# Performance work log

Measured on AMD Instinct MI355X. Metric: run time of the kernel, lower is better.

Reference implementation:

```python
import math
import jax, jax.numpy as jnp
from jax import lax


D_MODEL = 1024
BATCH = 8
SEQ = 2048
DEPTH = 1
DEC_BATCH = 128
DEC_SEQ = 4
PAST_LEN = 16384

D_SSM = D_MODEL
SSM_HEAD_DIM = 64
SSM_HEADS = D_SSM // SSM_HEAD_DIM
SSM_GROUPS = 2
SSM_STATE = 128
SSM_CONV = 4
SSM_CHUNK = 128
D_XBC = D_SSM + 2 * SSM_GROUPS * SSM_STATE
D_POOL = D_MODEL
POOL_WINDOWS = (2, 4, 8, 16)
POOL_GROUPS = len(POOL_WINDOWS)
POOL_GROUP_DIM = D_POOL // POOL_GROUPS
POOL_HIST = max(POOL_WINDOWS) - 1
D_MIX = D_SSM + D_POOL
D_IN_PROJ = D_SSM + D_XBC + SSM_HEADS + D_POOL
N_MEM = 256
MEM_HEADS = 4
MEM_HEAD_DIM = D_MODEL // MEM_HEADS
D_FF = 2816
FFN_CONV = 3
EPS = 1e-6


def rmsnorm(x, g):
    xf = x.astype(jnp.float32)
    y = xf * lax.rsqrt(jnp.mean(xf * xf, axis=-1, keepdims=True) + EPS)
    return (y * g.astype(jnp.float32)).astype(x.dtype)


def gated_group_rmsnorm(y, z, g):
    shp = y.shape
    t = (y * jax.nn.silu(z)).astype(jnp.float32).reshape(shp[:-1] + (SSM_GROUPS, shp[-1] // SSM_GROUPS))
    t = t * lax.rsqrt(jnp.mean(t * t, axis=-1, keepdims=True) + EPS)
    return (t.reshape(shp) * g.astype(jnp.float32)).astype(y.dtype)


def causal_dwconv(prev, x, w, b):
    width = w.shape[0]
    seqlen = x.shape[1]
    ext = jnp.concatenate([prev, x], axis=1)
    y = b + sum(ext[:, k:k + seqlen] * w[k] for k in range(width))
    return y, ext[:, ext.shape[1] - (width - 1):]


def ssd_chunked(x, dt, a, b_in, c_in, h0):
    bsz, seqlen, n_heads, hd = x.shape
    n_groups, n_state = b_in.shape[2], b_in.shape[3]
    rep = n_heads // n_groups
    q = min(SSM_CHUNK, seqlen)
    nc = -(-seqlen // q)
    pad = nc * q - seqlen
    f32 = jnp.float32

    def chunked(t):
        t = jnp.pad(t.astype(f32), [(0, 0), (0, pad)] + [(0, 0)] * (t.ndim - 2))
        return t.reshape((bsz, nc, q) + t.shape[2:])

    xdt = chunked(x * dt[..., None]).reshape(bsz, nc, q, n_groups, rep, hd)
    da = chunked(dt * a).reshape(bsz, nc, q, n_groups, rep)
    bc = chunked(b_in)
    cc = chunked(c_in)
    acs = jnp.cumsum(da, axis=2)
    seg = acs[:, :, :, None] - acs[:, :, None, :]
    causal = jnp.tril(jnp.ones((q, q), dtype=bool))[None, None, :, :, None, None]
    decay = jnp.where(causal, jnp.exp(jnp.where(causal, seg, 0.0)), 0.0)
    cb = jnp.einsum('bclgn,bcsgn->bclsg', cc, bc)
    y_diag = jnp.einsum('bclsg,bclsgr,bcsgrp->bclgrp', cb, decay, xdt)
    decay_end = jnp.exp(acs[:, :, -1:] - acs)
    chunk_states = jnp.einsum('bcsgn,bcsgr,bcsgrp->bcgrpn', bc, decay_end, xdt)
    chunk_decay = jnp.exp(acs[:, :, -1])

    def step(h, inp):
        s, dcy = inp
        return h * dcy[..., None, None] + s, h

    h_init = h0.astype(f32).reshape(bsz, n_groups, rep, hd, n_state)
    h_final, h_prev = lax.scan(step, h_init, (jnp.moveaxis(chunk_states, 1, 0), jnp.moveaxis(chunk_decay, 1, 0)))
    h_prev = jnp.moveaxis(h_prev, 0, 1)
    y_off = jnp.einsum('bclgn,bcgrpn,bclgr->bclgrp', cc, h_prev, jnp.exp(acs))
    y = (y_diag + y_off).reshape(bsz, nc * q, n_heads, hd)[:, :seqlen]
    return y.astype(x.dtype), h_final.reshape(bsz, n_heads, hd, n_state).astype(h0.dtype)


def multiscale_pool(prev, v, start):
    seqlen = v.shape[1]
    ext = jnp.concatenate([prev, v], axis=1)
    cs = jnp.pad(jnp.cumsum(ext.astype(jnp.float32), axis=1), [(0, 0), (1, 0), (0, 0)])
    pos = start + jnp.arange(seqlen)
    e = POOL_HIST + 1
    outs = []
    for gi, w in enumerate(POOL_WINDOWS):
        lo, hi = gi * POOL_GROUP_DIM, (gi + 1) * POOL_GROUP_DIM
        win = cs[:, e:e + seqlen, lo:hi] - cs[:, e - w:e - w + seqlen, lo:hi]
        cnt = jnp.minimum(pos + 1, w).astype(jnp.float32)[None, :, None]
        outs.append(win / cnt)
    pooled = jnp.concatenate(outs, axis=-1) - v.astype(jnp.float32)
    return pooled.astype(v.dtype), ext[:, ext.shape[1] - POOL_HIST:]


def memory_kv(mem, norm_memkv, w_mk, w_mv):
    bsz = mem.shape[0]
    hm = rmsnorm(mem, norm_memkv)
    k = (hm @ w_mk).reshape(bsz, N_MEM, MEM_HEADS, MEM_HEAD_DIM)
    v = (hm @ w_mv).reshape(bsz, N_MEM, MEM_HEADS, MEM_HEAD_DIM)
    return k, v


def hybrid_layer(x, mem_k, mem_v, ssm_h, conv_buf, pool_buf, ffn_buf, start,
                 norm_mix, w_in, ssm_conv_w, ssm_conv_b, ssm_dt_bias, ssm_a_log, ssm_d, ssm_norm,
                 w_pool, pool_scale, w_out, norm_mem, w_mq, w_mo,
                 norm_ffn, w_up, ffn_conv_w, ffn_conv_b, w_down):
    bsz, seqlen, _ = x.shape
    f32 = jnp.float32
    h = rmsnorm(x, norm_mix)
    proj = h @ w_in
    z, xbc, dt_raw, v_pool = jnp.split(proj, [D_SSM, D_SSM + D_XBC, D_SSM + D_XBC + SSM_HEADS], axis=-1)
    xbc, conv_new = causal_dwconv(conv_buf, xbc, ssm_conv_w, ssm_conv_b)
    xbc = jax.nn.silu(xbc)
    xs, b_ssm, c_ssm = jnp.split(xbc, [D_SSM, D_SSM + SSM_GROUPS * SSM_STATE], axis=-1)
    xs = xs.reshape(bsz, seqlen, SSM_HEADS, SSM_HEAD_DIM)
    dt = jax.nn.softplus((dt_raw + ssm_dt_bias).astype(f32))
    a = -jnp.exp(ssm_a_log.astype(f32))
    y, ssm_new = ssd_chunked(xs, dt, a,
                             b_ssm.reshape(bsz, seqlen, SSM_GROUPS, SSM_STATE),
                             c_ssm.reshape(bsz, seqlen, SSM_GROUPS, SSM_STATE), ssm_h)
    y = y + xs * ssm_d[:, None]
    y = gated_group_rmsnorm(y.reshape(bsz, seqlen, D_SSM), z, ssm_norm)
    pooled, pool_new = multiscale_pool(pool_buf, v_pool, start)
    pooled = jnp.einsum('blgc,gcd->blgd', pooled.reshape(bsz, seqlen, POOL_GROUPS, POOL_GROUP_DIM), w_pool)
    pooled = pooled.reshape(bsz, seqlen, D_POOL) * pool_scale
    x = x + jnp.concatenate([y, pooled], axis=-1) @ w_out
    h = rmsnorm(x, norm_mem)
    qm = (h @ w_mq).reshape(bsz, seqlen, MEM_HEADS, MEM_HEAD_DIM)
    s = jnp.einsum('blhd,bmhd->bhlm', qm, mem_k).astype(f32) * (MEM_HEAD_DIM ** -0.5)
    pr = jax.nn.softmax(s, axis=-1).astype(x.dtype)
    o = jnp.einsum('bhlm,bmhd->blhd', pr, mem_v).reshape(bsz, seqlen, D_MODEL)
    x = x + o @ w_mo
    h = rmsnorm(x, norm_ffn)
    u = h @ w_up
    u, ffn_new = causal_dwconv(ffn_buf, u, ffn_conv_w, ffn_conv_b)
    g, val = jnp.split(u, [D_FF], axis=-1)
    x = x + (jax.nn.silu(g) * val) @ w_down
    return x, ssm_new, conv_new, pool_new, ffn_new


def setup_inputs(seed: int = 0) -> dict:
    key = jax.random.key(seed)
    ks = iter(jax.random.split(key, 48))
    f32 = jnp.float32

    def nrm(shape, scale):
        return jax.random.normal(next(ks), shape, f32) * scale

    def gain(shape):
        return 1.0 + nrm(shape, 0.02)

    dt0 = jnp.exp(jax.random.uniform(next(ks), (DEPTH, SSM_HEADS), f32)
                  * (math.log(0.1) - math.log(0.001)) + math.log(0.001))
    dt_bias = dt0 + jnp.log(-jnp.expm1(-dt0))
    a_log = jnp.log(jax.random.uniform(next(ks), (DEPTH, SSM_HEADS), f32, 1.0, 16.0))
    return {
        'x_prompt': nrm((BATCH, SEQ, D_MODEL), 1.0),
        'x_sample': nrm((DEC_BATCH, DEC_SEQ, D_MODEL), 1.0),
        'mem_prompt': nrm((BATCH, N_MEM, D_MODEL), 1.0),
        'state_ssm': nrm((DEPTH, DEC_BATCH, SSM_HEADS, SSM_HEAD_DIM, SSM_STATE), 0.1),
        'state_ssm_conv': nrm((DEPTH, DEC_BATCH, SSM_CONV - 1, D_XBC), 1.0),
        'state_pool': nrm((DEPTH, DEC_BATCH, POOL_HIST, D_POOL), 1.0),
        'state_ffn_conv': nrm((DEPTH, DEC_BATCH, FFN_CONV - 1, 2 * D_FF), 1.0),
        'cache_mem_k': nrm((DEPTH, DEC_BATCH, N_MEM, MEM_HEADS, MEM_HEAD_DIM), 1.0),
        'cache_mem_v': nrm((DEPTH, DEC_BATCH, N_MEM, MEM_HEADS, MEM_HEAD_DIM), 1.0),
        'norm_mix': gain((DEPTH, D_MODEL)),
        'w_in': nrm((DEPTH, D_MODEL, D_IN_PROJ), D_MODEL ** -0.5),
        'ssm_conv_w': nrm((DEPTH, SSM_CONV, D_XBC), 0.5),
        'ssm_conv_b': nrm((DEPTH, D_XBC), 0.02),
        'ssm_dt_bias': dt_bias,
        'ssm_a_log': a_log,
        'ssm_d': 1.0 + nrm((DEPTH, SSM_HEADS), 0.1),
        'ssm_norm': gain((DEPTH, D_SSM)),
        'w_pool': nrm((DEPTH, POOL_GROUPS, POOL_GROUP_DIM, POOL_GROUP_DIM), POOL_GROUP_DIM ** -0.5),
        'pool_scale': 1.0 + nrm((DEPTH, D_POOL), 0.1),
        'w_out': nrm((DEPTH, D_MIX, D_MODEL), D_MIX ** -0.5),
        'norm_mem': gain((DEPTH, D_MODEL)),
        'norm_memkv': gain((DEPTH, D_MODEL)),
        'w_mq': nrm((DEPTH, D_MODEL, D_MODEL), D_MODEL ** -0.5),
        'w_mk': nrm((DEPTH, D_MODEL, D_MODEL), D_MODEL ** -0.5),
        'w_mv': nrm((DEPTH, D_MODEL, D_MODEL), D_MODEL ** -0.5),
        'w_mo': nrm((DEPTH, D_MODEL, D_MODEL), D_MODEL ** -0.5),
        'norm_ffn': gain((DEPTH, D_MODEL)),
        'w_up': nrm((DEPTH, D_MODEL, 2 * D_FF), D_MODEL ** -0.5),
        'ffn_conv_w': nrm((DEPTH, FFN_CONV, 2 * D_FF), 0.5),
        'ffn_conv_b': nrm((DEPTH, 2 * D_FF), 0.02),
        'w_down': nrm((DEPTH, D_FF, D_MODEL), D_FF ** -0.5),
        'final_norm': gain((D_MODEL,)),
    }


def reference(x_prompt, x_sample, mem_prompt, state_ssm, state_ssm_conv, state_pool, state_ffn_conv,
              cache_mem_k, cache_mem_v,
              norm_mix, w_in, ssm_conv_w, ssm_conv_b, ssm_dt_bias, ssm_a_log, ssm_d, ssm_norm,
              w_pool, pool_scale, w_out, norm_mem, norm_memkv, w_mq, w_mk, w_mv, w_mo,
              norm_ffn, w_up, ffn_conv_w, ffn_conv_b, w_down, final_norm):
    layer_params = [norm_mix, w_in, ssm_conv_w, ssm_conv_b, ssm_dt_bias, ssm_a_log, ssm_d, ssm_norm,
                    w_pool, pool_scale, w_out, norm_mem, w_mq, w_mo,
# ... rest of the reference not shown
```

## Files before the change

kernel.hip:

```cpp
#include <hip/hip_runtime.h>
#include <hip/hip_cooperative_groups.h>
#include <cstdio>
namespace cg = cooperative_groups;

typedef unsigned short bf16_t;
typedef short bf16x8 __attribute__((ext_vector_type(8)));
typedef short s16x4 __attribute__((ext_vector_type(4)));
typedef float f32x4 __attribute__((ext_vector_type(4)));
typedef unsigned u32x4 __attribute__((ext_vector_type(4)));
typedef unsigned u32x2 __attribute__((ext_vector_type(2)));
#define LDSB __attribute__((address_space(3)))

constexpr int TP = 16384, TS = 512, TT = TP + TS;
constexpr int NTHR = 512;
constexpr int LDS_BYTES = 139264 + 256;
constexpr float EPS = 1e-6f;
#ifndef PHASE_MASK
#define PHASE_MASK 0xFFFF
#endif
#ifndef REPEAT_MASK
#define REPEAT_MASK 0
#endif
#ifndef PROBE3
#define PROBE3 0
// ... 7 lines not shown
constexpr size_t O_SSMP = O_YS + (size_t)TS * 1024;
constexpr size_t O_SSMS = O_SSMP + (size_t)8 * 16 * 64 * 128;
constexpr size_t O_CONVP = O_SSMS + (size_t)128 * 16 * 64 * 128;
constexpr size_t O_CONVS = O_CONVP + (size_t)8 * 3 * 1536;
constexpr size_t O_POOLP = O_CONVS + (size_t)128 * 3 * 1536;
constexpr size_t O_POOLS = O_POOLP + (size_t)8 * 15 * 1024;
constexpr size_t O_FFNP = O_POOLS + (size_t)128 * 15 * 1024;
constexpr size_t O_FFNS = O_FFNP + (size_t)8 * 2 * 5632;
constexpr size_t O_MK = O_FFNS + (size_t)128 * 2 * 5632;
constexpr size_t O_MV = O_MK + (size_t)8 * 256 * 1024;

constexpr size_t W_WIN = 0;
constexpr size_t W_WPOOL = W_WIN + (size_t)3584 * 1024 * 2;
constexpr size_t W_WOUT = W_WPOOL + (size_t)4 * 256 * 256 * 2;
constexpr size_t W_WMQ = W_WOUT + (size_t)1024 * 2048 * 2;
constexpr size_t W_WMK = W_WMQ + (size_t)1024 * 1024 * 2;
constexpr size_t W_WMV = W_WMK + (size_t)1024 * 1024 * 2;
constexpr size_t W_WMO = W_WMV + (size_t)1024 * 1024 * 2;
constexpr size_t W_WUP = W_WMO + (size_t)1024 * 1024 * 2;
constexpr size_t W_WDOWN = W_WUP + (size_t)5632 * 1024 * 2;
constexpr size_t W_H = W_WDOWN + (size_t)1024 * 2816 * 2;
constexpr size_t W_HM = W_H + (size_t)TT * 1024 * 2;
constexpr size_t W_KB = W_HM + (size_t)2048 * 1024 * 2;
constexpr size_t W_VT = W_KB + (size_t)2048 * 1024 * 2;
constexpr size_t W_DT = W_VT + (size_t)2048 * 1024 * 2;
constexpr size_t W_XRES = W_DT + (size_t)TT * 16 * 4;
constexpr size_t W_ARENA = W_XRES + (size_t)TT * 1024 * 4;
constexpr size_t W_Z = W_ARENA;
constexpr size_t W_PROJ2 = W_Z + (size_t)TT * 1024 * 2;
constexpr size_t W_XACT = W_PROJ2 + (size_t)TT * 2560 * 2;
constexpr size_t W_POOLED = W_XACT + (size_t)TT * 1536 * 2;
constexpr size_t W_Y = W_POOLED + (size_t)TT * 1024 * 2;
constexpr size_t W_MIX = W_Y + (size_t)TT * 1024 * 2;
constexpr size_t W_END_A = W_MIX + (size_t)TT * 2048 * 2;
constexpr size_t W_Q = W_PROJ2;
constexpr size_t W_P = W_Q + (size_t)TT * 1024 * 2;
constexpr size_t W_O = W_P + (size_t)TP * 1024 * 2;
constexpr size_t W_U = W_ARENA;
constexpr size_t W_ACT = W_U + (size_t)TT * 5632 * 2;
constexpr size_t W_END_C = W_ACT + (size_t)TT * 2816 * 2;
constexpr size_t W_BAR = W_END_A;
constexpr size_t W_SS1 = W_BAR + 16384;
constexpr size_t W_SS2 = W_SS1 + (size_t)TT * 4;
constexpr size_t W_SS3 = W_SS2 + (size_t)TT * 4;
constexpr size_t W_WLO = W_SS3 + (size_t)TT * 4;
constexpr size_t W_TOTAL = W_WLO + (size_t)1024 * 1024 * 2;
static_assert(W_O + (size_t)TT * 1024 * 2 <= W_POOLED, "era B overflow");
static_assert(W_END_C <= W_END_A, "era C overflow");

struct Params {
    const float *x_prompt, *x_sample, *mem_prompt, *state_ssm, *state_conv, *state_pool, *state_ffn, *cache_k, *cache_v;
    const float *norm_mix, *w_in, *conv_w, *conv_b, *dt_bias, *a_log, *ssm_d, *ssm_norm, *w_pool, *pool_scale, *w_out;
    const float *norm_mem, *norm_memkv, *w_mq, *w_mk, *w_mv, *w_mo, *norm_ffn, *w_up, *ffn_w, *ffn_b, *w_down, *final_norm;
    float* out;
    char* ws;
    int ph_lo, ph_hi;
};

typedef const __attribute__((address_space(4))) Params* PP;

__device__ __forceinline__ unsigned pk2(float lo, float hi) { unsigned r; asm("v_cvt_pk_bf16_f32 %0, %1, %2" : "=v"(r) : "v"(lo), "v"(hi)); return r; }
__device__ __forceinline__ bf16_t f2bf(float f) { return (bf16_t)(pk2(f, 0.f) & 0xffffu); }
__device__ __forceinline__ float bf2f(bf16_t b) { return __uint_as_float(((unsigned)b) << 16); }
__device__ __forceinline__ float bflo(unsigned u) { return __uint_as_float(u << 16); }
__device__ __forceinline__ float bfhi(unsigned u) { return __uint_as_float(u & 0xffff0000u); }
__device__ __forceinline__ void unpack8(u32x4 v, float (&f)[8]) {
    f[0] = bflo(v.x); f[1] = bfhi(v.x); f[2] = bflo(v.y); f[3] = bfhi(v.y); f[4] = bflo(v.z); f[5] = bfhi(v.z); f[6] = bflo(v.w); f[7] = bfhi(v.w);
}
__device__ __forceinline__ u32x4 pack8(const float (&f)[8]) { u32x4 r; r.x = pk2(f[0], f[1]); r.y = pk2(f[2], f[3]); r.z = pk2(f[4], f[5]); r.w = pk2(f[6], f[7]); return r; }
__device__ __forceinline__ float wave_sum(float v) {
#pragma unroll
    for (int o = 1; o < 64; o <<= 1) v += __shfl_xor(v, o);
    return v;
}
__device__ __forceinline__ float wave_max(float v) {
#pragma unroll
    for (int o = 1; o < 64; o <<= 1) v = fmaxf(v, __shfl_xor(v, o));
    return v;
}
__device__ __forceinline__ float silu_f(float x) { return x / (1.0f + __expf(-x)); }

constexpr int HTB = 128 * 64 * 2;
__device__ __forceinline__ int lds_byte(int r, int c) { const int st = (r >> 4) * 2 + (c >> 5), rr = r & 15, cc = c & 31, ob = rr * 64 + cc * 2; return st * 1024 + (ob ^ (((ob >> 9) & 1) << 5)); }
__device__ __forceinline__ void stage_rc(int b, int& R, int& C) { const int st = b / 1024, sb = b % 1024, swz = sb ^ (((sb >> 9) & 1) << 5); R = (st >> 1) * 16 + swz / 64; C = (st & 1) * 32 + (swz % 64) / 2; }

enum { E_PROJ = 0, E_MEMKV, E_POOL, E_OUT, E_Q, E_QK, E_PV, E_MO, E_UP, E_DOWN, E_FOLD };

template <int EK>
__device__ __forceinline__ float epi_apply(PP P, int row, int col, f32x4 v) {
    char* ws = P->ws;
    if constexpr (EK == E_PROJ) {
        u32x2 o; o.x = pk2(v[0], v[1]); o.y = pk2(v[2], v[3]);
        if (col < 1024) *(u32x2*)((bf16_t*)(ws + W_Z) + (size_t)row * 1024 + col) = o;
        else *(u32x2*)((bf16_t*)(ws + W_PROJ2) + (size_t)row * 2560 + (col - 1024)) = o;
    } else if constexpr (EK == E_MEMKV) {
        if (col < 1024) {
            *(f32x4*)(P->out + O_MK + (size_t)row * 1024 + col) = v;
            u32x2 o; o.x = pk2(v[0], v[1]); o.y = pk2(v[2], v[3]);
            *(u32x2*)((bf16_t*)(ws + W_KB) + (size_t)row * 1024 + col) = o;
        } else {
            const int c = col - 1024;
            *(f32x4*)(P->out + O_MV + (size_t)row * 1024 + c) = v;
            const int b = row >> 8, m = row & 255, hh = c >> 8, d = c & 255;
            bf16_t* vt = (bf16_t*)(ws + W_VT) + ((size_t)(b * 4 + hh) * 256 + d) * 256 + m;
#pragma unroll
            for (int j = 0; j < 4; ++j) vt[j * 256] = f2bf(v[j]);
        }
    } else if constexpr (EK == E_POOL) {
        const f32x4 sc = *(const f32x4*)(P->pool_scale + col);
        u32x2 o; o.x = pk2(v[0] * sc[0], v[1] * sc[1]); o.y = pk2(v[2] * sc[2], v[3] * sc[3]);
        *(u32x2*)((bf16_t*)(ws + W_MIX) + (size_t)row * 2048 + 1024 + col) = o;
    } else if constexpr (EK == E_OUT) {
        const float* xin = row < TP ? P->x_prompt + (size_t)row * 1024 : P->x_sample + (size_t)(row - TP) * 1024;
        const f32x4 x = *(const f32x4*)(xin + col) + v;
        u32x2 o; o.x = pk2(x[0], x[1]); o.y = pk2(x[2], x[3]);
        *(u32x2*)((bf16_t*)(ws + W_H) + (size_t)row * 1024 + col) = o;
        return (x[0] * x[0] + x[1] * x[1]) + (x[2] * x[2] + x[3] * x[3]);
    } else if constexpr (EK == E_Q) {
        u32x2 o; o.x = pk2(v[0], v[1]); o.y = pk2(v[2], v[3]);
        *(u32x2*)((bf16_t*)(ws + W_Q) + (size_t)row * 1024 + col) = o;
    } else if constexpr (EK == E_PV) {
        u32x2 o; o.x = pk2(v[0], v[1]); o.y = pk2(v[2], v[3]);
        *(u32x2*)((bf16_t*)(ws + W_O) + (size_t)row * 1024 + col) = o;
    } else if constexpr (EK == E_MO || EK == E_DOWN) {
        u32x2* hp = (u32x2*)((bf16_t*)(ws + W_H) + (size_t)row * 1024 + col);
        const u32x2 hv = *hp;
        const f32x4 x = (f32x4){bflo(hv.x), bfhi(hv.x), bflo(hv.y), bfhi(hv.y)} + v;
        u32x2 o; o.x = pk2(x[0], x[1]); o.y = pk2(x[2], x[3]);
        *hp = o;
        return (x[0] * x[0] + x[1] * x[1]) + (x[2] * x[2] + x[3] * x[3]);
    } else if constexpr (EK == E_UP) {
        u32x2 o; o.x = pk2(v[0], v[1]); o.y = pk2(v[2], v[3]);
        *(u32x2*)((bf16_t*)(ws + W_U) + (size_t)row * 5632 + col) = o;
    }
    return 0.f;
}
template <int EK>
__device__ __forceinline__ float epi_rowscale(PP P, int row) {
    if constexpr (EK == E_Q) return rsqrtf(((const float*)(P->ws + W_SS1))[row] * (1.0f / 1024.0f) + EPS) * 0.0625f;
    else if constexpr (EK == E_UP) return rsqrtf(((const float*)(P->ws + W_SS2))[row] * (1.0f / 1024.0f) + EPS);
    else return 1.0f;
}
__device__ __forceinline__ float epi_apply_rt(PP P, int ekind, int row, int col, f32x4 v) {
    switch (ekind) {
    case E_FOLD: { u32x2 o; o.x = pk2(v[0], v[1]); o.y = pk2(v[2], v[3]); *(u32x2*)((bf16_t*)(P->ws + W_WOUT) + (size_t)row * 2048 + 1024 + col) = o; return 0.f; }
    case E_OUT: return epi_apply<E_OUT>(P, row, col, v);
    case E_Q: return epi_apply<E_Q>(P, row, col, v * epi_rowscale<E_Q>(P, row));
    case E_MO: return epi_apply<E_MO>(P, row, col, v);
    default: return epi_apply<E_DOWN>(P, row, col, v);
    }
}
template <int EK>
__device__ __forceinline__ void epi_loop(PP P, const f32x4 (&acc)[2][2][4][2], int rbase, int cbase, int fq) {
#pragma unroll
    for (int ai = 0; ai < 2; ++ai)
#pragma unroll
        for (int m = 0; m < 4; ++m) {
            const int row = rbase + ai * 128 + m * 16;
            const float rs = epi_rowscale<EK>(P, row);
            float ss = 0.f;
#pragma unroll
            for (int bj = 0; bj < 2; ++bj)
#pragma unroll
                for (int n = 0; n < 2; ++n) {
                    if constexpr (EK == E_Q || EK == E_UP) ss += epi_apply<EK>(P, row, cbase + bj * 128 + n * 16, acc[ai][bj][m][n] * rs);
                    else ss += epi_apply<EK>(P, row, cbase + bj * 128 + n * 16, acc[ai][bj][m][n]);
                }
            if constexpr (EK == E_OUT || EK == E_MO || EK == E_DOWN) {
                ss += __shfl_xor(ss, 16); ss += __shfl_xor(ss, 32);
                if (fq == 0) unsafeAtomicAdd((float*)(P->ws + (EK == E_OUT ? W_SS1 : EK == E_MO ? W_SS2 : W_SS3)) + row, ss);
            }
        }
}

struct PhaseCfg { const char* A; const char* B; int lda, ldb, K, nbig, nsmall, ncol64, ekind; };
__device__ __forceinline__ PhaseCfg phase_cfg(PP P, int gp) {
    const char* ws = P->ws; PhaseCfg c;
    switch (gp) {
    case 1:  c.A = ws + W_H;      c.B = ws + W_WIN;   c.lda = 1024; c.ldb = 1024; c.K = 1024; c.nbig = 66 * 14 + 64; c.nsmall = 512; c.ncol64 = 16; c.ekind = E_PROJ; break;
    case 3:  c.A = ws + W_POOLED; c.B = ws + W_WPOOL; c.lda = 1024; c.ldb = 256;  c.K = 256;  c.nbig = 256; c.nsmall = 256; c.ncol64 = 16; c.ekind = E_POOL; break;
    case 5:  c.A = ws + W_MIX;    c.B = ws + W_WOUT;  c.lda = 2048; c.ldb = 2048; c.K = 2048; c.nbig = 256; c.nsmall = 256; c.ncol64 = 16; c.ekind = E_OUT; break;
    case 7:  c.A = ws + W_H;      c.B = ws + W_WMQ;   c.lda = 1024; c.ldb = 1024; c.K = 1024; c.nbig = 256; c.nsmall = 256; c.ncol64 = 16; c.ekind = E_Q; break;
    case 8:  c.A = ws + W_Q;      c.B = ws + W_KB;    c.lda = 1024; c.ldb = 1024; c.K = 256;  c.nbig = 256; c.nsmall = 0;   c.ncol64 = 16; c.ekind = E_QK; break;
    case 9:  c.A = ws + W_P;      c.B = ws + W_VT;    c.lda = 1024; c.ldb = 256;  c.K = 256;  c.nbig = 256; c.nsmall = 0;   c.ncol64 = 16; c.ekind = E_PV; break;
    case 10: c.A = ws + W_O;      c.B = ws + W_WMO;   c.lda = 1024; c.ldb = 1024; c.K = 1024; c.nbig = 256; c.nsmall = 256; c.ncol64 = 16; c.ekind = E_MO; break;
    case 12: c.A = ws + W_H;      c.B = ws + W_WUP;   c.lda = 1024; c.ldb = 1024; c.K = 1024; c.nbig = 66 * 22; c.nsmall = 0; c.ncol64 = 88; c.ekind = E_UP; break;
    default: c.A = ws + W_ACT;    c.B = ws + W_WDOWN; c.lda = 2816; c.ldb = 2816; c.K = 2816; c.nbig = 256; c.nsmall = 256; c.ncol64 = 16; c.ekind = E_DOWN; break;
    }
    return c;
}
struct UnitD { const char* A; const char* B; int row0, col0, ekind; };
__device__ __forceinline__ void map_unit(int L, int nM, int nN, int& pm, int& pn) {
    const int nwg = nM * nN, q = nwg >> 3, r = nwg & 7, xcd = L & 7, off = L >> 3;
    const int wgid = (xcd < r ? xcd * (q + 1) : r * (q + 1) + (xcd - r) * q) + off;
    const int nig = 8 * nN, gid = wgid / nig, fm = gid * 8, gsz = (nM - fm) < 8 ? (nM - fm) : 8;
    const int w = wgid - gid * nig;
    pm = fm + w % gsz; pn = w / gsz;
}
__device__ __forceinline__ UnitD unit_decode(PP P, const PhaseCfg& c, int gp, int L) {
    UnitD d; d.ekind = c.ekind;
    int pm, pn;
    switch (gp) {
    case 1:
        if (L < 924) { map_unit(L, 66, 14, pm, pn); d.A = c.A + (size_t)pm * 256 * 2048; d.B = c.B + (size_t)pn * 256 * 2048; }
        else { map_unit(L - 924, 8, 8, pm, pn); d.A = P->ws + W_HM + (size_t)pm * 256 * 2048; d.B = P->ws + W_WMK + (size_t)pn * 256 * 2048; d.ekind = E_MEMKV; }
        break;
    case 3: map_unit(L, 64, 4, pm, pn); d.A = c.A + (size_t)pm * 256 * 2048 + pn * 512; d.B = c.B + (size_t)pn * 131072; break;
    case 8: map_unit(L, 64, 4, pm, pn); d.A = c.A + (size_t)pm * 256 * 2048 + pn * 512; d.B = c.B + (size_t)(pm >> 3) * 256 * 2048 + pn * 512; break;
    case 9: map_unit(L, 64, 4, pm, pn); d.A = c.A + (size_t)pm * 256 * 2048 + pn * 512; d.B = c.B + (size_t)((pm >> 3) * 4 + pn) * 131072; break;
    case 12: map_unit(L, 66, 22, pm, pn); d.A = c.A + (size_t)pm * 256 * 2048; d.B = c.B + (size_t)pn * 256 * 2048; break;
    default: map_unit(L, 64, 4, pm, pn); d.A = c.A + (size_t)pm * 256 * c.lda * 2; d.B = c.B + (size_t)pn * 256 * c.ldb * 2; break;
    }
    d.row0 = pm * 256; d.col0 = pn * 256;
    return d;
}

__device__ __forceinline__ void gemm_phase(PP P, int gp, char* shm_g, int lb, int blk, int nblk, const int tid) {
    LDSB unsigned char* lds = (LDSB unsigned char*)shm_g;
    const int wid = __builtin_amdgcn_readfirstlane(tid >> 6), lane = tid & 63, wr = wid >> 2, wc = wid & 3, fr = lane & 15, fq = lane >> 4;
    const PhaseCfg cfg = phase_cfg(P, gp);
    const int K = cfg.K, nt = K / 64;
    unsigned voffA, voffB;
    { int R, C; stage_rc(tid * 16, R, C); voffA = (unsigned)(R * cfg.lda + C) * 2u; voffB = (unsigned)(R * cfg.ldb + C) * 2u; }
    const size_t qstepvoffA = (size_t)64 * cfg.lda * 2, qstepvoffB = (size_t)64 * cfg.ldb * 2;
    const size_t kstep = 128;
    const size_t hstepA = (size_t)128 * cfg.lda * 2, hstepB = (size_t)128 * cfg.ldb * 2;
    const unsigned ldsw = (unsigned)wid * 1024u;
    const int aoff = lds_byte(wr * 64 + fr, fq * 8), boff = lds_byte(wc * 32 + fr, fq * 8);
    const bool chain = (cfg.ekind != E_QK);
#define G_SA(b, h) (((b) * 2 + (h)) * HTB)
#define G_SB(b, h) ((4 + (b) * 2 + (h)) * HTB)
#define G_STAGE(bufoff, gbase, voff) do { \
        __builtin_amdgcn_global_load_lds((const unsigned*)((const char*)(gbase) + (voff)), (LDSB unsigned*)(lds + (bufoff) + ldsw), 16, 0, 0); \
        __builtin_amdgcn_global_load_lds((const unsigned*)((const char*)(gbase) + qstep##voff + (voff)), (LDSB unsigned*)(lds + (bufoff) + ldsw + 8192), 16, 0, 0); } while (0)
#define G_LDA(dst, b, h) do { _Pragma("unroll") for (int m = 0; m < 4; ++m) _Pragma("unroll") for (int k = 0; k < 2; ++k) dst[m][k] = *(const LDSB bf16x8*)(lds + G_SA(b, h) + aoff + m * 2048 + k * 1024); } while (0)
#define G_LDB(dst, b, h) do { _Pragma("unroll") for (int n = 0; n < 2; ++n) _Pragma("unroll") for (int k = 0; k < 2; ++k) dst[n][k] = *(const LDSB bf16x8*)(lds + G_SB(b, h) + boff + n * 2048 + k * 1024); } while (0)
#define G_MMA(ai, bj, Af, Bf) do { __builtin_amdgcn_s_setprio(1); _Pragma("unroll") for (int m = 0; m < 4; ++m) _Pragma("unroll") for (int n = 0; n < 2; ++n) _Pragma("unroll") for (int k = 0; k < 2; ++k) \
        acc[ai][bj][m][n] = __builtin_amdgcn_mfma_f32_16x16x32_bf16(Bf[n][k], Af[m][k], acc[ai][bj][m][n], 0, 0, 0); __builtin_amdgcn_s_setprio(0); } while (0)
#define G_WAIT_V(n) asm volatile("s_waitcnt vmcnt(" #n ")" ::: "memory")
#define G_WAIT_L(n) asm volatile("s_waitcnt lgkmcnt(" #n ")" ::: "memory")
#define G_BAR __builtin_amdgcn_s_barrier()
#define G_SCHED __builtin_amdgcn_sched_barrier(0)
    int u = blk;
    while (u < cfg.nbig) {
        UnitD cur = unit_decode(P, cfg, gp, u);
        f32x4 acc[2][2][4][2];
#pragma unroll
        for (int a = 0; a < 2; ++a)
#pragma unroll
            for (int b = 0; b < 2; ++b)
#pragma unroll
                for (int m = 0; m < 4; ++m)
#pragma unroll
                    for (int n = 0; n < 2; ++n) acc[a][b][m][n] = (f32x4){0.f, 0.f, 0.f, 0.f};
        bf16x8 At[4][2], B0[2][2], B1[2][2];
        const char* cA = cur.A; const char* cB = cur.B;
        G_STAGE(G_SB(0, 0), cB, voffB); G_STAGE(G_SA(0, 0), cA, voffA); G_STAGE(G_SB(0, 1), cB + hstepB, voffB); G_STAGE(G_SA(0, 1), cA + hstepA, voffA);
        if (wr == 1) G_BAR;
        G_WAIT_V(4); G_BAR;
        G_STAGE(G_SB(1, 0), cB + kstep, voffB); G_STAGE(G_SA(1, 0), cA + kstep, voffA); G_STAGE(G_SB(1, 1), cB + hstepB + kstep, voffB);
        G_WAIT_V(6); G_BAR;
        for (;;) {
            const bool has_next = chain && (u + nblk < cfg.nbig);
            UnitD nxt = cur;
            if (has_next) nxt = unit_decode(P, cfg, gp, u + nblk);
            const char* nA = nxt.A; const char* nB = nxt.B;
            for (int t = 0; t < nt; t += 2) {
                const bool last = (t == nt - 2);
                const char* a1 = cA + (size_t)(t + 1) * kstep;
                const char* a2 = last ? nA : cA + (size_t)(t + 2) * kstep; const char* b2 = last ? nB : cB + (size_t)(t + 2) * kstep;
                const char* a3 = a2 + kstep; const char* b3 = b2 + kstep;
                G_LDB(B0, 0, 0); G_SCHED; G_LDA(At, 0, 0); G_STAGE(G_SA(1, 1), a1 + hstepA, voffA);
                G_WAIT_L(8); G_BAR; G_WAIT_L(0); G_MMA(0, 0, At, B0); G_BAR; G_SCHED;
                G_LDB(B1, 0, 1); G_STAGE(G_SB(0, 0), b2, voffB);
                G_BAR; G_WAIT_L(0); G_MMA(0, 1, At, B1); G_BAR;
                G_LDA(At, 0, 1); G_STAGE(G_SA(0, 0), a2, voffA);
                G_BAR; G_WAIT_L(0); G_MMA(1, 0, At, B0); G_BAR; G_SCHED;
                G_STAGE(G_SB(0, 1), b2 + hstepB, voffB);
                G_WAIT_V(6); G_BAR; G_MMA(1, 1, At, B1); G_BAR;
                G_LDB(B0, 1, 0); G_SCHED; G_LDA(At, 1, 0); G_STAGE(G_SA(0, 1), a2 + hstepA, voffA);
                G_WAIT_L(8); G_BAR; G_WAIT_L(0); G_MMA(0, 0, At, B0); G_BAR; G_SCHED;
                G_LDB(B1, 1, 1); G_STAGE(G_SB(1, 0), b3, voffB);
                G_BAR; G_WAIT_L(0); G_MMA(0, 1, At, B1); G_BAR;
                G_LDA(At, 1, 1); G_STAGE(G_SA(1, 0), a3, voffA);
                G_BAR; G_WAIT_L(0); G_MMA(1, 0, At, B0); G_BAR; G_SCHED;
                G_STAGE(G_SB(1, 1), b3 + hstepB, voffB);
                G_WAIT_V(6); G_BAR; G_MMA(1, 1, At, B1); G_BAR;
            }
            if (chain) {
                const int rbase = cur.row0 + wr * 64 + fr, cbase = cur.col0 + wc * 32 + fq * 4;
                switch (cur.ekind) {
                case E_PROJ: epi_loop<E_PROJ>(P, acc, rbase, cbase, fq); break;
                case E_MEMKV: epi_loop<E_MEMKV>(P, acc, rbase, cbase, fq); break;
                case E_POOL: epi_loop<E_POOL>(P, acc, rbase, cbase, fq); break;
                case E_OUT: epi_loop<E_OUT>(P, acc, rbase, cbase, fq); break;
                case E_Q: epi_loop<E_Q>(P, acc, rbase, cbase, fq); break;
                case E_PV: epi_loop<E_PV>(P, acc, rbase, cbase, fq); break;
                case E_MO: epi_loop<E_MO>(P, acc, rbase, cbase, fq); break;
                case E_UP: epi_loop<E_UP>(P, acc, rbase, cbase, fq); break;
                default: epi_loop<E_DOWN>(P, acc, rbase, cbase, fq); break;
                }
            }
            if (!has_next) break;
#pragma unroll
            for (int a = 0; a < 2; ++a)
#pragma unroll
                for (int b = 0; b < 2; ++b)
#pragma unroll
                    for (int m = 0; m < 4; ++m)
#pragma unroll
                        for (int n = 0; n < 2; ++n) acc[a][b][m][n] = (f32x4){0.f, 0.f, 0.f, 0.f};
            cur = nxt; cA = nA; cB = nB; u += nblk;
        }
        G_WAIT_V(0);
        if (wr == 0) G_BAR;
        G_BAR;
        if (!chain) {
            float* redm = (float*)(shm_g + 131072);
            float* reds = (float*)(shm_g + 135168);
#pragma unroll
            for (int ai = 0; ai < 2; ++ai)
#pragma unroll
                for (int m = 0; m < 4; ++m) {
                    float t = -3.0e38f;
#pragma unroll
                    for (int bj = 0; bj < 2; ++bj)
#pragma unroll
                        for (int n = 0; n < 2; ++n)
#pragma unroll
                            for (int j = 0; j < 4; ++j) t = fmaxf(t, acc[ai][bj][m][n][j]);
                    t = fmaxf(t, __shfl_xor(t, 16)); t = fmaxf(t, __shfl_xor(t, 32));
                    if (fq == 0) redm[(ai * 128 + wr * 64 + m * 16 + fr) * 4 + wc] = t;
                }
            __syncthreads();
#pragma unroll
            for (int ai = 0; ai < 2; ++ai)
#pragma unroll
                for (int m = 0; m < 4; ++m) {
                    const f32x4 r = *(const f32x4*)(redm + (ai * 128 + wr * 64 + m * 16 + fr) * 4);
                    const float M = fmaxf(fmaxf(r[0], r[1]), fmaxf(r[2], r[3]));
                    float s = 0.f;
#pragma unroll
                    for (int bj = 0; bj < 2; ++bj)
#pragma unroll
                        for (int n = 0; n < 2; ++n)
#pragma unroll
                            for (int j = 0; j < 4; ++j) { const float e = __expf(acc[ai][bj][m][n][j] - M); acc[ai][bj][m][n][j] = e; s += e; }
                    s += __shfl_xor(s, 16); s += __shfl_xor(s, 32);
                    if (fq == 0) reds[(ai * 128 + wr * 64 + m * 16 + fr) * 4 + wc] = s;
                }
            __syncthreads();
#pragma unroll
            for (int ai = 0; ai < 2; ++ai)
#pragma unroll
                for (int m = 0; m < 4; ++m) {
                    const int rl = ai * 128 + wr * 64 + m * 16 + fr;
                    const f32x4 r = *(const f32x4*)(reds + rl * 4);
                    const float inv = 1.0f / ((r[0] + r[1]) + (r[2] + r[3]));
                    bf16_t* prow = (bf16_t*)(P->ws + W_P) + (size_t)(cur.row0 + rl) * 1024 + cur.col0;
#pragma unroll
                    for (int bj = 0; bj < 2; ++bj)
#pragma unroll
                        for (int n = 0; n < 2; ++n) {
                            const f32x4 v = acc[ai][bj][m][n];
                            u32x2 o; o.x = pk2(v[0] * inv, v[1] * inv); o.y = pk2(v[2] * inv, v[3] * inv);
                            *(u32x2*)(prow + bj * 128 + wc * 32 + n * 16 + fq * 4) = o;
                        }
                }
            __syncthreads();
        }
        u += nblk;
    }
#undef G_SA
#undef G_SB
#undef G_STAGE
#undef G_LDA
#undef G_LDB
#undef G_MMA
    const int rot = cfg.nbig % nblk;
    for (int s0 = (lb - rot + nblk) % nblk; s0 < cfg.nsmall; s0 += nblk) {
        const int pr = s0 / cfg.ncol64, pc = s0 % cfg.ncol64;
        const int row0 = (gp == 1 ? 0 : TP) + pr * 32, col0 = pc * 64;
        int lda_s = cfg.lda, ldb_s = cfg.ldb, K_s = K, ek_s = cfg.ekind;
        const bf16_t* Ab; const bf16_t* Bb;
        if (gp == 1) {
            const int g = pc >> 2; lda_s = 1024; ldb_s = 256; K_s = 256; ek_s = E_FOLD;
            Ab = (const bf16_t*)(P->ws + W_WLO) + (size_t)row0 * 1024 + g * 256; Bb = (const bf16_t*)(P->ws + W_WPOOL) + (size_t)g * 65536 + (size_t)(col0 - g * 256) * 256;
        } else { Ab = (const bf16_t*)cfg.A + (size_t)row0 * cfg.lda; Bb = (const bf16_t*)cfg.B + (size_t)col0 * cfg.ldb; }
        const int kw = K_s >> 3, nks = kw >> 5;
        f32x4 acc[2][4];
#pragma unroll
        for (int mi = 0; mi < 2; ++mi)
#pragma unroll
            for (int ni = 0; ni < 4; ++ni) acc[mi][ni] = (f32x4){0.f, 0.f, 0.f, 0.f};
        const bf16_t* ap = Ab + (size_t)fr * lda_s + wid * kw + fq * 8;
        const bf16_t* bp = Bb + (size_t)fr * ldb_s + wid * kw + fq * 8;
        for (int ks0 = 0; ks0 < nks; ks0 += 4) {
            bf16x8 a[4][2], b[4][4];
#pragma unroll
            for (int q = 0; q < 4; ++q) {
                const bool ok = ks0 + q < nks;
#pragma unroll
                for (int mi = 0; mi < 2; ++mi) { bf16x8 z = {0, 0, 0, 0, 0, 0, 0, 0}; if (ok) z = *(const bf16x8*)(ap + (size_t)mi * 16 * lda_s + (ks0 + q) * 32); a[q][mi] = z; }
#pragma unroll
                for (int ni = 0; ni < 4; ++ni) { bf16x8 z = {0, 0, 0, 0, 0, 0, 0, 0}; if (ok) z = *(const bf16x8*)(bp + (size_t)ni * 16 * ldb_s + (ks0 + q) * 32); b[q][ni] = z; }
            }
#pragma unroll
            for (int q = 0; q < 4; ++q)
#pragma unroll
                for (int mi = 0; mi < 2; ++mi)
#pragma unroll
                    for (int ni = 0; ni < 4; ++ni) acc[mi][ni] = __builtin_amdgcn_mfma_f32_16x16x32_bf16(b[q][ni], a[q][mi], acc[mi][ni], 0, 0, 0);
        }
        float* red = (float*)shm_g;
#pragma unroll
        for (int mi = 0; mi < 2; ++mi)
#pragma unroll
            for (int ni = 0; ni < 4; ++ni) *(f32x4*)(red + wid * 2048 + (mi * 16 + fr) * 64 + ni * 16 + fq * 4) = acc[mi][ni];
        __syncthreads();
        {
            const int r = tid >> 4, c = (tid & 15) * 4;
            f32x4 v = *(const f32x4*)(red + r * 64 + c);
#pragma unroll
            for (int w = 1; w < 8; ++w) v += *(const f32x4*)(red + w * 2048 + r * 64 + c);
            float ss = epi_apply_rt(P, ek_s, row0 + r, col0 + c, v);
            if (cfg.ekind == E_OUT || cfg.ekind == E_MO || cfg.ekind == E_DOWN) {
                ss += __shfl_xor(ss, 1); ss += __shfl_xor(ss, 2); ss += __shfl_xor(ss, 4); ss += __shfl_xor(ss, 8);
                if ((tid & 15) == 0) unsafeAtomicAdd((float*)(P->ws + (cfg.ekind == E_OUT ? W_SS1 : cfg.ekind == E_MO ? W_SS2 : W_SS3)) + row0 + r, ss);
            }
        }
        __syncthreads();
    }
}

struct TrDesc { const float* src; bf16_t* dst; const float* gain; int ld_src, ld_dst, k0, n0s, n0d; };
__device__ __forceinline__ TrDesc tr_decode(PP P, int i) {
    char* ws = P->ws; TrDesc d; d.gain = nullptr;
    if (i < 896) { const int kt = i / 56, ntl = i % 56; d.n0d = ntl * 64; d.n0s = d.n0d < 2560 ? d.n0d : d.n0d + 16; d.src = P->w_in; d.ld_src = 3600; d.dst = (bf16_t*)(ws + W_WIN); d.ld_dst = 1024; d.k0 = kt * 64; return d; }
    i -= 896;
    if (i < 512) { const int kt = i >> 4, ntl = i & 15; d.ld_src = 1024; d.n0s = d.n0d = ntl * 64;
        if (kt < 16) { d.src = P->w_out; d.dst = (bf16_t*)(ws + W_WOUT); d.ld_dst = 2048; d.k0 = kt * 64; }
        else { d.src = P->w_out + (size_t)1024 * 1024; d.dst = (bf16_t*)(ws + W_WLO); d.ld_dst = 1024; d.k0 = (kt - 16) * 64; }
        return d; }
    i -= 512;
    if (i < 1024) { const int wsel = i >> 8, r = i & 255, kt = r >> 4, ntl = r & 15;
        d.src = wsel == 0 ? P->w_mq : wsel == 1 ? P->w_mk : wsel == 2 ? P->w_mv : P->w_mo;
        d.dst = (bf16_t*)(ws + (wsel == 0 ? W_WMQ : wsel == 1 ? W_WMK : wsel == 2 ? W_WMV : W_WMO));
        d.gain = wsel == 0 ? P->norm_mem : nullptr; d.ld_src = 1024; d.ld_dst = 1024; d.k0 = kt * 64; d.n0s = d.n0d = ntl * 64; return d; }
    i -= 1024;
    if (i < 1408) { const int kt = i / 88, ntl = i % 88; d.src = P->w_up; d.ld_src = 5632; d.dst = (bf16_t*)(ws + W_WUP); d.ld_dst = 1024; d.gain = P->norm_ffn; d.k0 = kt * 64; d.n0s = d.n0d = ntl * 64; return d; }
    i -= 1408;
    { const int kt = i >> 4, ntl = i & 15; d.src = P->w_down; d.ld_src = 1024; d.dst = (bf16_t*)(ws + W_WDOWN); d.ld_dst = 2816; d.k0 = kt * 64; d.n0s = d.n0d = ntl * 64; return d; }
}

__device__ __forceinline__ void phase_prep(PP P, char* shm, int blk, int nblk, const int tid) {
    const int wid = tid >> 6, lane = tid & 63;
    float* tiles = (float*)shm;
    float* wdt = (float*)(shm + 69632);
    for (int i = blk * NTHR + tid; i < 3 * TT; i += nblk * NTHR) ((float*)(P->ws + W_SS1))[i] = 0.f;
    for (int i = (blk * NTHR + tid) * 4; i < 4 * 65536; i += nblk * NTHR * 4) {
        const f32x4 wv = *(const f32x4*)(P->w_pool + i), sv = *(const f32x4*)(P->pool_scale + (i >> 16) * 256 + (i & 255));
        u32x2 o; o.x = pk2(wv[0] * sv[0], wv[1] * sv[1]); o.y = pk2(wv[2] * sv[2], wv[3] * sv[3]);
        *(u32x2*)((bf16_t*)(P->ws + W_WPOOL) + i) = o;
    }
    for (int i = tid; i < 1024 * 16; i += NTHR) { const int k = i >> 4, hd = i & 15; wdt[hd * 1024 + k] = P->w_in[(size_t)k * 3600 + 2560 + hd]; }
    __syncthreads();
    char* ws = P->ws;
    constexpr int NGRP = (TT + 2048) / 32;
    for (int it = blk; it < NGRP; it += nblk) {
        const int rbase = it * 32 + wid * 4;
        const bool ismem = rbase >= TT;
        f32x4 xv[4][4];
#pragma unroll
        for (int r = 0; r < 4; ++r) {
            const int row = (ismem ? rbase - TT : rbase) + r;
            const float* xr = ismem ? P->mem_prompt + (size_t)row * 1024 : (row < TP ? P->x_prompt + (size_t)row * 1024 : P->x_sample + (size_t)(row - TP) * 1024);
#pragma unroll
            for (int j = 0; j < 4; ++j) xv[r][j] = __builtin_nontemporal_load((const f32x4*)(xr + j * 256 + lane * 4));
        }
        const float* gg = ismem ? P->norm_memkv : P->norm_mix;
#pragma unroll
        for (int r = 0; r < 4; ++r) {
            const int row = (ismem ? rbase - TT : rbase) + r;
            bf16_t* orow = (bf16_t*)(ws + (ismem ? W_HM : W_H)) + (size_t)row * 1024;
            float ss = 0.f;
#pragma unroll
            for (int j = 0; j < 4; ++j) ss += xv[r][j][0] * xv[r][j][0] + xv[r][j][1] * xv[r][j][1] + xv[r][j][2] * xv[r][j][2] + xv[r][j][3] * xv[r][j][3];
            ss = wave_sum(ss);
            const float rstd = rsqrtf(ss * (1.0f / 1024.0f) + EPS);
#pragma unroll
            for (int j = 0; j < 4; ++j) { const f32x4 g4 = *(const f32x4*)(gg + j * 256 + lane * 4); xv[r][j] = xv[r][j] * rstd * g4;
                u32x2 o; o.x = pk2(xv[r][j][0], xv[r][j][1]); o.y = pk2(xv[r][j][2], xv[r][j][3]); *(u32x2*)(orow + j * 256 + lane * 4) = o; }
            if (!ismem) {
                float mine = 0.f;
#pragma unroll
                for (int hd = 0; hd < 16; ++hd) {
                    float acc = 0.f;
#pragma unroll
                    for (int j = 0; j < 4; ++j) { const f32x4 w4 = *(const f32x4*)(wdt + hd * 1024 + j * 256 + lane * 4); acc += xv[r][j][0] * w4[0] + xv[r][j][1] * w4[1] + xv[r][j][2] * w4[2] + xv[r][j][3] * w4[3]; }
                    acc = wave_sum(acc);
                    if (lane == hd) mine = acc;
                }
                if (lane < 16) { const float x = mine + P->dt_bias[lane]; const float ey = __expf(-fabsf(x)); const float l1p = ey < 0.03f ? ey * (1.0f - ey * (0.5f - ey * (0.33333333f - 0.25f * ey))) : __logf(1.0f + ey); const float sp = fmaxf(x, 0.f) + l1p; ((float*)(ws + W_DT))[(size_t)row * 16 + lane] = sp; }
            }
        }
    }
    __syncthreads();
    const int kr = tid >> 4, nc = (tid & 15) * 4, tn = tid >> 3, tk8 = (tid & 7) * 8;
    for (int it = blk; it < 4544; it += 4 * nblk) {
        f32x4 v[4][2];
#pragma unroll
        for (int q = 0; q < 4; ++q) {
            const int i = it + q * nblk;
            if (i < 4544) { const TrDesc d = tr_decode(P, i);
#pragma unroll
                for (int h = 0; h < 2; ++h) { const int k = kr + h * 32; f32x4 t = __builtin_nontemporal_load((const f32x4*)(d.src + (size_t)(d.k0 + k) * d.ld_src + d.n0s + nc)); if (d.gain) t *= d.gain[d.k0 + k]; v[q][h] = t; } }
        }
#pragma unroll
        for (int q = 0; q < 4; ++q) {
            if (it + q * nblk < 4544) { float* tile = tiles + q * (64 * 65);
#pragma unroll
                for (int h = 0; h < 2; ++h) { const int k = kr + h * 32; tile[k * 65 + nc + 0] = v[q][h][0]; tile[k * 65 + nc + 1] = v[q][h][1]; tile[k * 65 + nc + 2] = v[q][h][2]; tile[k * 65 + nc + 3] = v[q][h][3]; } }
        }
        __syncthreads();
#pragma unroll
        for (int q = 0; q < 4; ++q) {
            const int i = it + q * nblk;
            if (i < 4544) { const TrDesc d = tr_decode(P, i); const float* tile = tiles + q * (64 * 65); float f[8];
#pragma unroll
                for (int e2 = 0; e2 < 8; ++e2) f[e2] = tile[(tk8 + e2) * 65 + tn];
                *(u32x4*)(d.dst + (size_t)(d.n0d + tn) * d.ld_dst + d.k0 + tk8) = pack8(f); }
        }
        __syncthreads();
    }
}

__device__ __forceinline__ u32x4 ld8(const bf16_t* p) { return *(const u32x4*)p; }

__device__ __forceinline__ void phase_convpool(PP P, int gtid, int nthreads) {
    char* ws = P->ws;
    const bf16_t* proj2 = (const bf16_t*)(ws + W_PROJ2);
    bf16_t* xact = (bf16_t*)(ws + W_XACT);
    bf16_t* pooled = (bf16_t*)(ws + W_POOLED);
    for (int idx = gtid; idx < 1152 * 320; idx += nthreads) {
        const int run = idx / 320, cg = idx % 320;
        const bool samp = run >= 1024;
        int t0, len, bidx, tl0;
        if (!samp) { t0 = run * 16; len = 16; bidx = t0 >> 11; tl0 = t0 & 2047; } else { bidx = run - 1024; t0 = TP + bidx * 4; len = 4; tl0 = 0; }
        if (cg < 192) {
            const int c0 = cg * 8;
            float w0[8], w1[8], w2[8], w3[8], bs[8], h0[8], h1[8], h2[8];
#pragma unroll
            for (int e = 0; e < 8; ++e) { w0[e] = P->conv_w[c0 + e]; w1[e] = P->conv_w[1536 + c0 + e]; w2[e] = P->conv_w[3072 + c0 + e]; w3[e] = P->conv_w[4608 + c0 + e]; bs[e] = P->conv_b[c0 + e]; }
            if (samp) {
#pragma unroll
                for (int e = 0; e < 8; ++e) { h0[e] = P->state_conv[(size_t)(bidx * 3 + 0) * 1536 + c0 + e]; h1[e] = P->state_conv[(size_t)(bidx * 3 + 1) * 1536 + c0 + e]; h2[e] = P->state_conv[(size_t)(bidx * 3 + 2) * 1536 + c0 + e]; }
            } else if (tl0 > 0) {
                unpack8(ld8(proj2 + (size_t)(t0 - 3) * 2560 + c0), h0); unpack8(ld8(proj2 + (size_t)(t0 - 2) * 2560 + c0), h1); unpack8(ld8(proj2 + (size_t)(t0 - 1) * 2560 + c0), h2);
            } else {
#pragma unroll
                for (int e = 0; e < 8; ++e) { h0[e] = 0.f; h1[e] = 0.f; h2[e] = 0.f; }
            }
            u32x4 rx[16];
#pragma unroll
            for (int j = 0; j < 16; ++j) { if (j < len) rx[j] = ld8(proj2 + (size_t)(t0 + j) * 2560 + c0); }
#pragma unroll
            for (int j = 0; j < 16; ++j) {
                if (j < len) {
                float x3[8], y[8]; unpack8(rx[j], x3);
#pragma unroll
                for (int e = 0; e < 8; ++e) { const float v = bs[e] + w0[e] * h0[e] + w1[e] * h1[e] + w2[e] * h2[e] + w3[e] * x3[e]; y[e] = silu_f(v); }
                *(u32x4*)(xact + (size_t)(t0 + j) * 1536 + c0) = pack8(y);
                if (samp) { if (j >= 1) { float* o = P->out + O_CONVS + (size_t)(bidx * 3 + j - 1) * 1536 + c0;
#pragma unroll
                        for (int e = 0; e < 8; ++e) o[e] = x3[e]; } }
                else { const int tl = tl0 + j; if (tl >= 2045) { float* o = P->out + O_CONVP + (size_t)(bidx * 3 + tl - 2045) * 1536 + c0;
#pragma unroll
                        for (int e = 0; e < 8; ++e) o[e] = x3[e]; } }
#pragma unroll
                for (int e = 0; e < 8; ++e) { h0[e] = h1[e]; h1[e] = h2[e]; h2[e] = x3[e]; }
                }
            }
        } else {
            const int c0 = (cg - 192) * 8; const int win = 2 << (c0 >> 8);
            const bf16_t* vp = proj2 + 1536 + c0;
            const float* prev = P->state_pool + (size_t)bidx * 15 * 1024 + c0;
            float sum[8];
#pragma unroll
            for (int e = 0; e < 8; ++e) sum[e] = 0.f;
            if (samp) {
                for (int jj = 1; jj < win; ++jj) {
#pragma unroll
                    for (int e = 0; e < 8; ++e) sum[e] += prev[(size_t)(15 - jj) * 1024 + e]; }
                float* o = P->out + O_POOLS + (size_t)bidx * 15 * 1024 + c0;
                for (int i = 0; i < 11; ++i) {
#pragma unroll
                    for (int e = 0; e < 8; ++e) o[(size_t)i * 1024 + e] = prev[(size_t)(i + 4) * 1024 + e]; }
            } else if (tl0 > 0) {
                for (int jj = 1; jj < win; ++jj) { float v[8]; unpack8(ld8(vp + (size_t)(t0 - jj) * 2560), v);
#pragma unroll
                    for (int e = 0; e < 8; ++e) sum[e] += v[e]; }
            }
            u32x4 rp[16];
#pragma unroll
            for (int j = 0; j < 16; ++j) { if (j < len) rp[j] = ld8(vp + (size_t)(t0 + j) * 2560); }
#pragma unroll
            for (int j = 0; j < 16; ++j) {
                if (j >= len) continue;
                float v[8], o8[8]; unpack8(rp[j], v);
                const int tl = tl0 + j;
                const float inv = 1.0f / (float)(samp ? win : (tl + 1 < win ? tl + 1 : win));
#pragma unroll
                for (int e = 0; e < 8; ++e) { sum[e] += v[e]; o8[e] = sum[e] * inv - v[e]; }
                *(u32x4*)((bf16_t*)(ws + W_MIX) + (size_t)(t0 + j) * 2048 + 1024 + c0) = pack8(o8);
                const int to = j - win + 1;
                if (samp) {
                    if (to >= 0) { float q[8]; unpack8(ld8(vp + (size_t)(t0 + to) * 2560), q);
#pragma unroll
                        for (int e = 0; e < 8; ++e) sum[e] -= q[e]; }
                    else {
#pragma unroll
                        for (int e = 0; e < 8; ++e) sum[e] -= prev[(size_t)(15 + to) * 1024 + e]; }
                    float* o = P->out + O_POOLS + (size_t)(bidx * 15 + 11 + j) * 1024 + c0;
#pragma unroll
                    for (int e = 0; e < 8; ++e) o[e] = v[e];
                } else {
                    if (tl0 + to >= 0) { float q[8]; unpack8(ld8(vp + (size_t)(t0 + to) * 2560), q);
#pragma unroll
                        for (int e = 0; e < 8; ++e) sum[e] -= q[e]; }
                    if (tl >= 2033) { float* o = P->out + O_POOLP + (size_t)(bidx * 15 + tl - 2033) * 1024 + c0;
#pragma unroll
                        for (int e = 0; e < 8; ++e) o[e] = v[e]; }
                }
            }
        }
    }
}

constexpr int CS_STR = 136;
constexpr int X_STR = 40;
__device__ __forceinline__ s16x4 tr_read(const bf16_t* p) { return __builtin_bit_cast(s16x4, __builtin_amdgcn_ds_read_tr16_b64_v4i16((LDSB s16x4*)p)); }

#define LDS_BARRIER() asm volatile("s_waitcnt lgkmcnt(0)\n\ts_barrier" ::: "memory")
__device__ __forceinline__ void ssd_prompt(PP P, int item, char* shm, const int tid) {
    const int w = tid >> 6, lane = tid & 63, fr = lane & 15, fq = lane >> 4;
    const int b = item >> 5, hd = (item >> 1) & 15, ph = item & 1, g = hd >> 3;
    const float a = -expf(P->a_log[hd]);
    const float Dh = P->ssm_d[hd];
    char* ws = P->ws;
    const bf16_t* xact = (const bf16_t*)(ws + W_XACT);
    const float* dtb = (const float*)(ws + W_DT);
    bf16_t* ybuf = (bf16_t*)(ws + W_Y);
    bf16_t* Cs = (bf16_t*)(shm);
    bf16_t* Bs = (bf16_t*)(shm + 34816);
    bf16_t* Xd = (bf16_t*)(shm + 69632);
    bf16_t* X2 = (bf16_t*)(shm + 69632 + 10240);
    bf16_t* Ht = (bf16_t*)(shm + 69632 + 20480);
    float* acs = (float*)(shm + 69632 + 30720);
    float* dts = (float*)(shm + 69632 + 31232);
    f32x4 Hacc[2];
    Hacc[0] = (f32x4){0.f, 0.f, 0.f, 0.f}; Hacc[1] = (f32x4){0.f, 0.f, 0.f, 0.f};
    const int q4 = fr >> 2, p4 = fr & 3;
    u32x4 pc[4], pb[4], px; float pd0, pd1;
    const int ls = tid >> 4, ln8 = (tid & 15) * 8;
    const int xs = tid >> 2, xp8 = (tid & 3) * 8;
#define SSD_PREFETCH(cc) do { const int _t0 = b * 2048 + (cc) * 128; \
        _Pragma("unroll") for (int i = 0; i < 4; ++i) { const bf16_t* src = xact + (size_t)(_t0 + ls + i * 32) * 1536 + g * 128 + ln8; pc[i] = *(const u32x4*)(src + 1280); pb[i] = *(const u32x4*)(src + 1024); } \
        px = *(const u32x4*)(xact + (size_t)(_t0 + xs) * 1536 + hd * 64 + ph * 32 + xp8); \
        pd0 = dtb[(size_t)(_t0 + 2 * lane) * 16 + hd]; pd1 = dtb[(size_t)(_t0 + 2 * lane + 1) * 16 + hd]; } while (0)
    SSD_PREFETCH(0);
    for (int c = 0; c < 16; ++c) {
        const int t0 = b * 2048 + c * 128;
        if (w == 0) {
            const float d0 = pd0, d1 = pd1;
            const float s = (d0 + d1) * a; float v = s;
#pragma unroll
            for (int off = 1; off < 64; off <<= 1) { const float t = __shfl_up(v, off); if (lane >= off) v += t; }
            const float excl = v - s;
            acs[2 * lane] = excl + d0 * a; acs[2 * lane + 1] = v; dts[2 * lane] = d0; dts[2 * lane + 1] = d1;
        }
#pragma unroll
        for (int pt = 0; pt < 2; ++pt) { u32x2 o; o.x = pk2(Hacc[pt][0], Hacc[pt][1]); o.y = pk2(Hacc[pt][2], Hacc[pt][3]); *(u32x2*)(Ht + (w * 16 + fr) * X_STR + pt * 16 + fq * 4) = o; }
#pragma unroll
// ... 499 lines not shown
```

Baseline: 1.232 ms.

## Permute in_proj/up weight columns so GEMM epilogue stores 8 contiguous bf16

During the weight transpose prep, the columns of the in-projection and up-projection weights are permuted within 32-column groups. Each lane's two 16-column MFMA fragments then map to eight consecutive output columns. The PROJ and UP epilogues get a dedicated path that packs both fragments into one 16-byte store instead of several narrower stores. This relies on the permutation exactly matching the MFMA output layout, and on every consumer of these outputs still seeing the correct columns.

```diff
diff --git a/kernel.hip b/kernel.hip
--- a/kernel.hip
+++ b/kernel.hip
@@ -183,6 +183,26 @@
 }
 template <int EK>
 __device__ __forceinline__ void epi_loop(PP P, const f32x4 (&acc)[2][2][4][2], int rbase, int cbase, int fq) {
+    if constexpr (EK == E_PROJ || EK == E_UP) {
+        const int cb8 = cbase + 4 * fq;
+#pragma unroll
+        for (int ai = 0; ai < 2; ++ai)
+#pragma unroll
+            for (int m = 0; m < 4; ++m) {
+                const int row = rbase + ai * 128 + m * 16;
+                const float rs = epi_rowscale<EK>(P, row);
+#pragma unroll
+                for (int bj = 0; bj < 2; ++bj) {
+                    const f32x4 v0 = acc[ai][bj][m][0] * rs, v1 = acc[ai][bj][m][1] * rs;
+                    u32x4 o; o.x = pk2(v0[0], v0[1]); o.y = pk2(v0[2], v0[3]); o.z = pk2(v1[0], v1[1]); o.w = pk2(v1[2], v1[3]);
+                    const int col = cb8 + bj * 128;
+                    if constexpr (EK == E_UP) *(u32x4*)((bf16_t*)(P->ws + W_U) + (size_t)row * 5632 + col) = o;
+                    else { if (col < 1024) *(u32x4*)((bf16_t*)(P->ws + W_Z) + (size_t)row * 1024 + col) = o;
+                           else *(u32x4*)((bf16_t*)(P->ws + W_PROJ2) + (size_t)row * 2560 + (col - 1024)) = o; }
+                }
+            }
+        return;
+    }
 #pragma unroll
     for (int ai = 0; ai < 2; ++ai)
 #pragma unroll
@@ -464,10 +484,11 @@
     }
 }
 
-struct TrDesc { const float* src; bf16_t* dst; const float* gain; int ld_src, ld_dst, k0, n0s, n0d; };
+__device__ __forceinline__ int perm32(int rho) { const int n = rho >> 4, i = rho & 15; return 8 * (i >> 2) + 4 * n + (i & 3); }
+struct TrDesc { const float* src; bf16_t* dst; const float* gain; int ld_src, ld_dst, k0, n0s, n0d, perm; };
 __device__ __forceinline__ TrDesc tr_decode(PP P, int i) {
-    char* ws = P->ws; TrDesc d; d.gain = nullptr;
-    if (i < 896) { const int kt = i / 56, ntl = i % 56; d.n0d = ntl * 64; d.n0s = d.n0d < 2560 ? d.n0d : d.n0d + 16; d.src = P->w_in; d.ld_src = 3600; d.dst = (bf16_t*)(ws + W_WIN); d.ld_dst = 1024; d.k0 = kt * 64; return d; }
+    char* ws = P->ws; TrDesc d; d.gain = nullptr; d.perm = 0;
+    if (i < 896) { const int kt = i / 56, ntl = i % 56; d.n0d = ntl * 64; d.n0s = d.n0d < 2560 ? d.n0d : d.n0d + 16; d.src = P->w_in; d.ld_src = 3600; d.dst = (bf16_t*)(ws + W_WIN); d.ld_dst = 1024; d.k0 = kt * 64; d.perm = 1; return d; }
     i -= 896;
     if (i < 512) { const int kt = i >> 4, ntl = i & 15; d.ld_src = 1024; d.n0s = d.n0d = ntl * 64;
         if (kt < 16) { d.src = P->w_out; d.dst = (bf16_t*)(ws + W_WOUT); d.ld_dst = 2048; d.k0 = kt * 64; }
@@ -479,7 +500,7 @@
         d.dst = (bf16_t*)(ws + (wsel == 0 ? W_WMQ : wsel == 1 ? W_WMK : wsel == 2 ? W_WMV : W_WMO));
         d.gain = wsel == 0 ? P->norm_mem : nullptr; d.ld_src = 1024; d.ld_dst = 1024; d.k0 = kt * 64; d.n0s = d.n0d = ntl * 64; return d; }
     i -= 1024;
-    if (i < 1408) { const int kt = i / 88, ntl = i % 88; d.src = P->w_up; d.ld_src = 5632; d.dst = (bf16_t*)(ws + W_WUP); d.ld_dst = 1024; d.gain = P->norm_ffn; d.k0 = kt * 64; d.n0s = d.n0d = ntl * 64; return d; }
+    if (i < 1408) { const int kt = i / 88, ntl = i % 88; d.src = P->w_up; d.ld_src = 5632; d.dst = (bf16_t*)(ws + W_WUP); d.ld_dst = 1024; d.gain = P->norm_ffn; d.k0 = kt * 64; d.n0s = d.n0d = ntl * 64; d.perm = 1; return d; }
     i -= 1408;
     { const int kt = i >> 4, ntl = i & 15; d.src = P->w_down; d.ld_src = 1024; d.dst = (bf16_t*)(ws + W_WDOWN); d.ld_dst = 2816; d.k0 = kt * 64; d.n0s = d.n0d = ntl * 64; return d; }
 }
@@ -558,8 +579,9 @@
         for (int q = 0; q < 4; ++q) {
             const int i = it + q * nblk;
             if (i < 4544) { const TrDesc d = tr_decode(P, i); const float* tile = tiles + q * (64 * 65); float f[8];
-#pragma unroll
-                for (int e2 = 0; e2 < 8; ++e2) f[e2] = tile[(tk8 + e2) * 65 + tn];
+                const int sc = d.perm ? (tn & 32) + perm32(tn & 31) : tn;
+#pragma unroll
+                for (int e2 = 0; e2 < 8; ++e2) f[e2] = tile[(tk8 + e2) * 65 + sc];
                 *(u32x4*)(d.dst + (size_t)(d.n0d + tn) * d.ld_dst + d.k0 + tk8) = pack8(f); }
         }
         __syncthreads();
```

Result: faster. 1.205 ms (-2.2%).
